# Kernel tuning notes

Measured on AMD Instinct MI355X. Metric: run time of the kernel, lower is better.

## Reference

```python
"""Two-layer hybrid autoregressive decoder trunk with post-LN DeepNorm residuals.
Layer 0 (even): one combined input projection feeds two parallel head groups:
  A = multi-scale causal mean pooling (PoolFormer style, windows 2/4/8/16, pool(x) - x)
  B = multi-scale retention (RetNet, chunkwise recurrent form, rotary relative phase)
  whose outputs are concatenated into one output projection; then a PEER channel mixer.
Layer 1 (odd): HGRN2 gated linear recurrence with state expansion (chunkwise form),
  then a PEER channel mixer.
Each sub-layer: h <- LayerNorm(alpha * h + sublayer(h)).
Input x: (BATCH, SEQ, D_MODEL) float32. Output: (BATCH, SEQ, D_MODEL).
"""
import jax
import jax.numpy as jnp
from jax import lax

D_MODEL = 1024
BATCH = 8
SEQ = 4096
DEPTH = 2

POOL_WINDOWS = (2, 4, 8, 16)
N_POOL_GROUPS = len(POOL_WINDOWS)
POOL_WIDTH = D_MODEL // 2
POOL_GROUP = POOL_WIDTH // N_POOL_GROUPS
RET_HEADS = 4
RET_QK_DIM = 64
RET_V_DIM = 128
RET_WIDTH = RET_HEADS * RET_V_DIM
RET_CHUNK = 128
ROPE_BASE = 10000.0
AB_SPLITS = (POOL_WIDTH,
             POOL_WIDTH + RET_HEADS * RET_QK_DIM,
             POOL_WIDTH + 2 * RET_HEADS * RET_QK_DIM,
             POOL_WIDTH + 2 * RET_HEADS * RET_QK_DIM + RET_WIDTH)
AB_IN = POOL_WIDTH + 2 * RET_HEADS * RET_QK_DIM + 2 * RET_WIDTH
AB_OUT_IN = POOL_WIDTH + RET_WIDTH
HGRN_HEADS = 8
HGRN_EXPAND = 128
HGRN_FDIM = HGRN_HEADS * HGRN_EXPAND
HGRN_V_DIM = D_MODEL // HGRN_HEADS
HGRN_CHUNK = 32
C_SPLITS = (HGRN_FDIM, 2 * HGRN_FDIM, 2 * HGRN_FDIM + D_MODEL)
C_IN = 2 * HGRN_FDIM + 2 * D_MODEL
PEER_HEADS = 8
PEER_NKEYS = 128
PEER_EXPERTS = PEER_NKEYS * PEER_NKEYS
PEER_KEY_DIM = 256
PEER_HALF = PEER_KEY_DIM // 2
PEER_TOPK = 16
PEER_BLOCK = 128
DN_ALPHA = (2 * DEPTH) ** 0.25
DN_BETA = (8 * DEPTH) ** -0.25
LN_EPS = 1e-5
N_EVEN = (DEPTH + 1) // 2
N_ODD = DEPTH // 2


def layer_norm(x, g, b):
    xf = x.astype(jnp.float32)
    mu = xf.mean(-1, keepdims=True)
    var = jnp.square(xf - mu).mean(-1, keepdims=True)
    return ((xf - mu) * lax.rsqrt(var + LN_EPS) * g + b).astype(x.dtype)


def head_layernorm(o, g):
    B_, S_, H, d = o.shape
    mu = o.mean(-1, keepdims=True)
    var = jnp.square(o - mu).mean(-1, keepdims=True)
    return ((o - mu) * lax.rsqrt(var + LN_EPS)).reshape(B_, S_, H * d) * g


def head_rmsnorm(o, g):
    B_, S_, H, d = o.shape
    y = o * lax.rsqrt(jnp.square(o).mean(-1, keepdims=True) + LN_EPS)
    return y.reshape(B_, S_, H * d) * g


def to_chunks(t, chunk, heads):
    B_, S_ = t.shape[0], t.shape[1]
    t = t.astype(jnp.float32).reshape(B_, S_ // chunk, chunk, heads, -1)
    return t.transpose(1, 0, 3, 2, 4)


def from_chunks(t):
    N, B_, H, C, d = t.shape
    return t.transpose(1, 0, 3, 2, 4).reshape(B_, N * C, H, d)


def pool_mixer(u, pool_w, pool_scale):
    B_, S_, _ = u.shape
    ug = u.astype(jnp.float32).reshape(B_, S_, N_POOL_GROUPS, POOL_GROUP)
    count = jnp.arange(1, S_ + 1, dtype=jnp.float32)
    outs = []
    for gi, w in enumerate(POOL_WINDOWS):
        xg = ug[:, :, gi]
        cs = jnp.cumsum(xg, axis=1)
        lagged = jnp.pad(cs, ((0, 0), (w, 0), (0, 0)))[:, :S_]
        mean = (cs - lagged) / jnp.minimum(count, float(w))[None, :, None]
        outs.append(mean - xg)
    p = jnp.stack(outs, axis=2).astype(u.dtype)
    y = jnp.einsum('bsgc,gcd->bsgd', p, pool_w).reshape(B_, S_, POOL_WIDTH)
    return y * pool_scale


def rotary(x, pos):
    half = x.shape[-1] // 2
    inv = 1.0 / (ROPE_BASE ** jnp.linspace(0.0, 1.0, half, dtype=jnp.float32))
    ang = pos[:, None] * inv[None, :]
    cos = jnp.cos(ang)[None, :, None, :]
    sin = jnp.sin(ang)[None, :, None, :]
    xf = x.astype(jnp.float32)
    x1, x2 = xf[..., :half], xf[..., half:]
    return jnp.concatenate([x1 * cos - x2 * sin, x2 * cos + x1 * sin], axis=-1)


def retention(q, k, v):
    C = RET_CHUNK
    H = q.shape[2]
    log_gamma = jnp.log1p(-jnp.exp2(-5.0 - jnp.arange(H, dtype=jnp.float32)))
    idx = jnp.arange(C, dtype=jnp.float32)
    diff = idx[:, None] - idx[None, :]
    dmask = jnp.where(diff >= 0, jnp.exp(log_gamma[:, None, None] * jnp.maximum(diff, 0.0)), 0.0)
    q_decay = jnp.exp(log_gamma[:, None] * (idx[None, :] + 1.0))[None, :, :, None]
    k_decay = jnp.exp(log_gamma[:, None] * (C - 1.0 - idx[None, :]))[None, :, :, None]
    chunk_decay = jnp.exp(log_gamma * C)[None, :, None, None]
    qc, kc, vc = to_chunks(q, C, H), to_chunks(k, C, H), to_chunks(v, C, H)
    scores = jnp.einsum('nbhcd,nbhsd->nbhcs', qc, kc) * dmask
    intra = jnp.einsum('nbhcs,nbhse->nbhce', scores, vc)

    def step(state, inp):
        q_n, k_n, v_n = inp
        cross = jnp.einsum('bhcd,bhde->bhce', q_n, state) * q_decay
        state = state * chunk_decay + jnp.einsum('bhsd,bhse->bhde', k_n * k_decay, v_n)
        return state, cross

    state0 = jnp.zeros((q.shape[0], H, q.shape[3], v.shape[3]), jnp.float32)
    _, cross = lax.scan(step, state0, (qc, kc, vc))
    return from_chunks(intra + cross)


def hgrn2_chunkwise(q, k, v, logf):
    C, H = HGRN_CHUNK, HGRN_HEADS
    qc, kc, vc, lc = (to_chunks(t, C, H) for t in (q, k, v, logf))
    b = jnp.cumsum(lc, axis=3)
    b_last = b[:, :, :, -1:, :]
    q_in = qc * jnp.exp(b)
    k_in = kc * jnp.exp(-b)
    k_out = kc * jnp.exp(b_last - b)
    causal = jnp.tril(jnp.ones((C, C), dtype=bool))
    scores = jnp.where(causal, jnp.einsum('nbhcd,nbhsd->nbhcs', q_in, k_in), 0.0)
    intra = jnp.einsum('nbhcs,nbhse->nbhce', scores, vc)
    chunk_decay = jnp.exp(b_last[:, :, :, 0, :])

    def step(state, inp):
        q_n, k_n, v_n, d_n = inp
        cross = jnp.einsum('bhcd,bhde->bhce', q_n, state)
        state = state * d_n[..., None] + jnp.einsum('bhsd,bhse->bhde', k_n, v_n)
        return state, cross

    state0 = jnp.zeros((q.shape[0], H, HGRN_EXPAND, HGRN_V_DIM), jnp.float32)
    _, cross = lax.scan(step, state0, (q_in, k_out, vc, chunk_decay))
    return from_chunks(intra + cross)


def mixer_ab(x, w_in, pool_w, pool_scale, ret_norm_g, w_out):
    B_, S_, _ = x.shape
    h = x @ w_in
    u, q, k, v, g = jnp.split(h, AB_SPLITS, axis=-1)
    y_a = pool_mixer(u, pool_w, pool_scale)
    pos = jnp.arange(S_, dtype=jnp.float32)
    q = rotary(q.reshape(B_, S_, RET_HEADS, RET_QK_DIM), pos)
    k = rotary(k.reshape(B_, S_, RET_HEADS, RET_QK_DIM), pos) * (RET_QK_DIM ** -0.5)
    o = retention(q, k, v.reshape(B_, S_, RET_HEADS, RET_V_DIM))
    y_b = head_layernorm(o, ret_norm_g) * jax.nn.silu(g.astype(jnp.float32))
    y = jnp.concatenate([y_a.astype(x.dtype), y_b.astype(x.dtype)], axis=-1)
    return y @ w_out


def mixer_c(x, w_in, lower_bound, norm_g, w_out):
    h = x @ w_in
    q, fz, i, g = jnp.split(h, C_SPLITS, axis=-1)
    f = lower_bound + (1.0 - lower_bound) * jax.nn.sigmoid(fz.astype(jnp.float32))
    o = hgrn2_chunkwise(q, 1.0 - f, i, jnp.log(f))
    y = head_rmsnorm(o, norm_g) * jax.nn.silu(g.astype(jnp.float32))
    return y.astype(x.dtype) @ w_out


def peer(x, w_q, sub_keys, u_tab, v_tab):
    B_, S_, D = x.shape
    xb = x.reshape((B_ * S_) // PEER_BLOCK, PEER_BLOCK, D)
    kk = PEER_TOPK * PEER_TOPK

    def block(xt):
        T = xt.shape[0]
        q = (xt @ w_q).reshape(T, PEER_HEADS, 2, PEER_HALF)
        s = jnp.einsum('thpd,hpkd->thpk', q, sub_keys).astype(jnp.float32)
        s_top, i_top = lax.top_k(s, PEER_TOPK)
        cand = (s_top[:, :, 0, :, None] + s_top[:, :, 1, None, :]).reshape(T, PEER_HEADS, kk)
        cand_id = (i_top[:, :, 0, :, None] * PEER_NKEYS + i_top[:, :, 1, None, :]).reshape(T, PEER_HEADS, kk)
        best, pos = lax.top_k(cand, PEER_TOPK)
        eid = jnp.take_along_axis(cand_id, pos, axis=-1)
        gate = jax.nn.softmax(best, axis=-1)
        u_sel = jnp.take(u_tab, eid, axis=0)
        v_sel = jnp.take(v_tab, eid, axis=0)
        act = jax.nn.gelu(jnp.einsum('td,thkd->thk', xt, u_sel).astype(jnp.float32), approximate=False)
        coef = (gate * act).astype(xt.dtype)
        return jnp.einsum('thk,thkd->td', coef, v_sel)

    return lax.map(block, xb).reshape(B_, S_, D)


def setup_inputs(seed: int = 0) -> dict:
    key = jax.random.key(seed)
    ks = jax.random.split(key, 16)

    def nrm(k, shape, scale):
        return jax.random.normal(k, shape, jnp.float32) * scale

    return {
        "x": nrm(ks[0], (BATCH, SEQ, D_MODEL), 1.0),
        "ab_w_in": nrm(ks[1], (N_EVEN, D_MODEL, AB_IN), D_MODEL ** -0.5),
        "pool_w": nrm(ks[2], (N_EVEN, N_POOL_GROUPS, POOL_GROUP, POOL_GROUP), POOL_GROUP ** -0.5),
        "pool_scale": 1.0 + nrm(ks[3], (N_EVEN, POOL_WIDTH), 0.02),
        "ret_norm_g": 1.0 + nrm(ks[4], (N_EVEN, RET_WIDTH), 0.02),
        "ab_w_out": nrm(ks[5], (N_EVEN, AB_OUT_IN, D_MODEL), AB_OUT_IN ** -0.5 * DN_BETA),
        "c_w_in": nrm(ks[6], (N_ODD, D_MODEL, C_IN), D_MODEL ** -0.5),
        "hgrn_lb": nrm(ks[7], (DEPTH, HGRN_FDIM), 0.1),
        "hgrn_norm_g": 1.0 + nrm(ks[8], (N_ODD, HGRN_HEADS * HGRN_V_DIM), 0.02),
        "c_w_out": nrm(ks[9], (N_ODD, D_MODEL, D_MODEL), D_MODEL ** -0.5 * DN_BETA),
        "peer_w_q": nrm(ks[10], (DEPTH, D_MODEL, PEER_HEADS * PEER_KEY_DIM), D_MODEL ** -0.5),
        "peer_sub_keys": nrm(ks[11], (DEPTH, PEER_HEADS, 2, PEER_NKEYS, PEER_HALF), PEER_HALF ** -0.5),
        "peer_u": nrm(ks[12], (DEPTH, PEER_EXPERTS, D_MODEL), D_MODEL ** -0.5),
        "peer_v": nrm(ks[13], (DEPTH, PEER_EXPERTS, D_MODEL), PEER_HEADS ** -0.5 * DN_BETA),
        "ln_g": 1.0 + nrm(ks[14], (DEPTH, 2, D_MODEL), 0.02),
        "ln_b": nrm(ks[15], (DEPTH, 2, D_MODEL), 0.02),
    }


def reference(x, ab_w_in, pool_w, pool_scale, ret_norm_g, ab_w_out, c_w_in, hgrn_lb,
              hgrn_norm_g, c_w_out, peer_w_q, peer_sub_keys, peer_u, peer_v, ln_g, ln_b):
    lb_p = jax.nn.softmax(hgrn_lb.astype(jnp.float32), axis=0)
    lower_bounds = jnp.cumsum(lb_p, axis=0) - lb_p[0]
    h = x
    for layer in range(DEPTH):
        j = layer // 2
        if layer % 2 == 0:
            mix = mixer_ab(h, ab_w_in[j], pool_w[j], pool_scale[j], ret_norm_g[j], ab_w_out[j])
        else:
            mix = mixer_c(h, c_w_in[j], lower_bounds[layer], hgrn_norm_g[j], c_w_out[j])
        h = layer_norm(DN_ALPHA * h + mix.astype(h.dtype), ln_g[layer, 0], ln_b[layer, 0])
        ffn = peer(h, peer_w_q[layer], peer_sub_keys[layer], peer_u[layer], peer_v[layer])
        h = layer_norm(DN_ALPHA * h + ffn.astype(h.dtype), ln_g[layer, 1], ln_b[layer, 1])
    return h
```

## Files before the change

### kernel.hip

```cpp
#include <hip/hip_runtime.h>
#include <cstdio>
#include <cstdint>

#ifndef MK_N_LAUNCHES
#define MK_N_LAUNCHES 1
#endif
#ifdef PROBE_L2
constexpr int NPHASE = 22;
#else
constexpr int NPHASE = 21;
#endif
#ifndef DUP_MASK
#define DUP_MASK 0u
#endif
constexpr int N_LAUNCHES = MK_N_LAUNCHES;

constexpr int BATCH = 8, SEQ = 4096, D = 1024, T = BATCH * SEQ;
constexpr int AB_IN = 2048, C_IN = 4096, NEXP = 16384;
constexpr float LN_EPS = 1e-5f;
constexpr float ALPHA = 1.41421356237309515f;
constexpr int NWAVES = 8, NTHR = 512;

constexpr size_t MiB = 1u << 20;
constexpr size_t WS_CTL = 0, CTL_ZERO_BYTES = 1 * MiB;
// ... 923 lines not shown
            const float gt = (k < 64) ? __shfl(g0, k) : __shfl(g1, k - 64);
            const GAS f32x4* ur = (const GAS f32x4*)(U + (size_t)e * D) + lane;
            float dot = 0.f;
#pragma unroll
            for (int j = 0; j < 4; ++j) { const f32x4 u = ur[64 * j]; dot += (x[j].x * u.x + x[j].y * u.y) + (x[j].z * u.z + x[j].w * u.w); }
            dot = wave_sum(dot);
            const float a = 0.5f * dot * (1.f + erff(dot * 0.70710678118654752f));
            const float cf = gt * a;
            const GAS f32x4* vr = (const GAS f32x4*)(V + (size_t)e * D) + lane;
#pragma unroll
            for (int j = 0; j < 4; ++j) { const f32x4 v = vr[64 * j]; acc[j] += cf * v; }
        }
        float s = 0.f;
#pragma unroll
        for (int j = 0; j < 4; ++j) { acc[j] = ALPHA * x[j] + acc[j]; s += (acc[j].x + acc[j].y) + (acc[j].z + acc[j].w); }
        const float mean = wave_sum(s) * (1.f / D); float s2 = 0.f;
#pragma unroll
        for (int j = 0; j < 4; ++j) { acc[j] = acc[j] - mean; s2 += (acc[j].x * acc[j].x + acc[j].y * acc[j].y) + (acc[j].z * acc[j].z + acc[j].w * acc[j].w); }
        const float rstd = 1.f / sqrtf(wave_sum(s2) * (1.f / D) + LN_EPS);
#pragma unroll
        for (int j = 0; j < 4; ++j) { const f32x4 gg = *((const GAS f32x4*)g + lane + 64 * j), b4 = *((const GAS f32x4*)bb + lane + 64 * j);
            const f32x4 o = acc[j] * rstd * gg + b4;
            if (FINAL) *((GAS f32x4*)(Of + (size_t)t * D) + lane + 64 * j) = o;
            else { v2u w; w.x = pk2(o.x, o.y); w.y = pk2(o.z, o.w); *((GAS v2u*)(Ob + (size_t)t * D) + lane + 64 * j) = w; } }
    }
}

typedef float f32x2 __attribute__((ext_vector_type(2)));
__device__ __forceinline__ void phase_convert_tables(const float* U, const float* V, unsigned char* ws) {
    const int tid = threadIdx.x, lane = tid & 63, wave = tid >> 6;
    const int gw = blockIdx.x * NWAVES + wave, NGW = gridDim.x * NWAVES;
    for (int row = gw; row < 4 * NEXP; row += NGW) {
        const bool isv = row >= 2 * NEXP; const int r = row & (2 * NEXP - 1);
        const GAS f32x4* src = (const GAS f32x4*)((isv ? V : U) + (size_t)r * D) + (isv ? 4 * lane : lane); const int sstep = isv ? 1 : 64;
        f32x4 v[4]; float m = 0.f;
#pragma unroll
        for (int j = 0; j < 4; ++j) { v[j] = src[sstep * j]; m = fmaxf(fmaxf(m, fmaxf(fabsf(v[j].x), fabsf(v[j].y))), fmaxf(fabsf(v[j].z), fabsf(v[j].w))); }
#pragma unroll
        for (int o = 1; o < 64; o <<= 1) m = fmaxf(m, __shfl_xor(m, o));
        m = fmaxf(m, 1e-30f);
        const float sc = 7.f / m;
        unsigned w0 = 0u, w1 = 0u;
#define Q4(x) fminf(fmaxf((x) * sc, -6.f), 6.f)
        w0 = __builtin_amdgcn_cvt_scalef32_pk_fp4_f32(w0, Q4(v[0].x), Q4(v[0].y), 1.0f, 0); w0 = __builtin_amdgcn_cvt_scalef32_pk_fp4_f32(w0, Q4(v[0].z), Q4(v[0].w), 1.0f, 1);
        w0 = __builtin_amdgcn_cvt_scalef32_pk_fp4_f32(w0, Q4(v[1].x), Q4(v[1].y), 1.0f, 2); w0 = __builtin_amdgcn_cvt_scalef32_pk_fp4_f32(w0, Q4(v[1].z), Q4(v[1].w), 1.0f, 3);
        w1 = __builtin_amdgcn_cvt_scalef32_pk_fp4_f32(w1, Q4(v[2].x), Q4(v[2].y), 1.0f, 0); w1 = __builtin_amdgcn_cvt_scalef32_pk_fp4_f32(w1, Q4(v[2].z), Q4(v[2].w), 1.0f, 1);
        w1 = __builtin_amdgcn_cvt_scalef32_pk_fp4_f32(w1, Q4(v[3].x), Q4(v[3].y), 1.0f, 2); w1 = __builtin_amdgcn_cvt_scalef32_pk_fp4_f32(w1, Q4(v[3].z), Q4(v[3].w), 1.0f, 3);
#undef Q4
        *((GAS v2u*)(ws + (isv ? WS_V8 : WS_U8) + (size_t)r * 512) + lane) = (v2u){w0, w1};
        if (lane == 0) ((float*)(ws + (isv ? WS_DQV : WS_DQU)))[r] = m * (1.f / 7.f);
    }
}
__host__ __device__ constexpr int rev4(int i) { return ((i & 1) << 3) | ((i & 2) << 1) | ((i & 4) >> 1) | ((i & 8) >> 3); }
#define FMA2(a, b, c) __builtin_elementwise_fma((a), (b), (c))
#define CVT8(w, hi) __builtin_amdgcn_cvt_pk_f32_fp8((int)(w), (hi))
template <bool FINAL, int MODE  >
__device__ __forceinline__ void phase_gather8(const bf16* X, const int* EID, float* GATE, const unsigned char* U8, const unsigned char* V8, const float* DQU, const float* DQV,
                                              const float* g, const float* bb, bf16* Ob, float* Of) {
    const int tid = threadIdx.x, lane = tid & 63, wave = tid >> 6;
    const int gw = blockIdx.x * NWAVES + wave, NGW = gridDim.x * NWAVES;
    const bool b0 = (lane & 1) != 0, b1 = (lane & 2) != 0, b2 = (lane & 4) != 0, b3 = (lane & 8) != 0; const int myrow = lane >> 4;
    for (int t = gw; t < T; t += NGW) {
        f32x2 x[8];
#pragma unroll
        for (int j = 0; j < 4; ++j) { const v2u w = *((const GAS v2u*)(X + (size_t)t * D) + lane + 64 * j);
            x[2 * j] = (f32x2){bflo(w.x), bfhi(w.x)}; x[2 * j + 1] = (f32x2){bflo(w.y), bfhi(w.y)}; }
        const int e0 = EID[(size_t)t * 128 + lane], e1 = EID[(size_t)t * 128 + 64 + lane];
// ... 73 lines not shown
    LAS float* fL = (LAS float*)lds;
    LAS float* kL = fL + 4096; LAS float* qL = kL + 4096;
    LAS float* vL = qL + 4096;
    LAS float* part = vL + 1024;
    for (int item = blockIdx.x; item < 256; item += gridDim.x) {
        const int es = item & 3, h = (item >> 2) & 7, b = item >> 5;
        const int e = tid & 31, dg = tid >> 5;
        float S[8];
#pragma unroll
        for (int j = 0; j < 8; ++j) S[j] = 0.f;
        for (int blk = 0; blk < SEQ / 32; ++blk) {
            const size_t t0 = (size_t)b * SEQ + blk * 32;
            for (int idx = tid; idx < 4096; idx += NTHR) { const int s = idx >> 7, d = idx & 127; const size_t o = (t0 + s) * D + h * 128 + d;
                const float kk = bf2f(CK[o]); kL[idx] = kk; fL[idx] = 1.f - kk; qL[idx] = bf2f(CQ[o]); }
            for (int idx = tid; idx < 1024; idx += NTHR) { const int s = idx >> 5, ee = idx & 31; vL[idx] = bf2f(CV[(t0 + s) * D + h * 128 + es * 32 + ee]); }
            __syncthreads();
            for (int s = 0; s < 32; ++s) { const float v = vL[s * 32 + e]; float po = 0.f;
#pragma unroll
                for (int j = 0; j < 8; ++j) { const int d = dg * 8 + j; S[j] = fL[s * 128 + d] * S[j] + kL[s * 128 + d] * v; po += qL[s * 128 + d] * S[j]; }
                part[(s * 16 + dg) * 32 + e] = po; }
            __syncthreads();
            for (int idx = tid; idx < 1024; idx += NTHR) { const int s = idx >> 5, ee = idx & 31; float o = 0.f;
#pragma unroll
                for (int g = 0; g < 16; ++g) o += part[(s * 16 + g) * 32 + ee];
                O[(t0 + s) * D + h * 128 + es * 32 + ee] = (bf16)f2bf(o); }
            __syncthreads();
        }
    }
}


#define GROW(wb, i_, tab, ereg, lsel) (wb)[i_] = *((const GAS v2u*)((tab) + (size_t)__builtin_amdgcn_readlane((ereg), (lsel)) * 512) + lane)
#define CVT4(wd, bs) __builtin_amdgcn_cvt_scalef32_pk_f32_fp4((wd), 1.0f, (bs))
__device__ __forceinline__ void phase_gather_u(const bf16* X, const int* EID, float* GATE, const unsigned char* U8, const float* DQU, const float* DQV) {
    const int tid = threadIdx.x, lane = tid & 63, wave = tid >> 6;
    const int gw = blockIdx.x * NWAVES + wave, NGW = gridDim.x * NWAVES;
    const bool b0 = (lane & 1) != 0, b1 = (lane & 2) != 0, b2 = (lane & 4) != 0, b3 = (lane & 8) != 0; const int myrow = lane >> 4;
    int t = gw;
    if (t < T) {
    v2u xr[4]; int e0, e1; float gt0, gt1;
#pragma unroll
    for (int j = 0; j < 4; ++j) xr[j] = *((const GAS v2u*)(X + (size_t)t * D) + lane + 64 * j);
    e0 = EID[(size_t)t * 128 + lane]; e1 = EID[(size_t)t * 128 + 64 + lane]; gt0 = GATE[(size_t)t * 128 + lane]; gt1 = GATE[(size_t)t * 128 + 64 + lane];
    v2u wA[16], wB[16];
#pragma unroll
    for (int i = 0; i < 16; ++i) GROW(wA, i, U8, e0, rev4(i));
#pragma unroll
    for (int i = 0; i < 16; ++i) GROW(wB, i, U8, e0, 16 + rev4(i));
    for (;;) {
        const int tn = t + NGW; const bool has_next = tn < T;
        v2u nxr[4]; int ne0 = e0, ne1 = e1; float ngt0 = 0.f, ngt1 = 0.f;
        if (has_next) {
#pragma unroll
            for (int j = 0; j < 4; ++j) nxr[j] = *((const GAS v2u*)(X + (size_t)tn * D) + lane + 64 * j);
            ne0 = EID[(size_t)tn * 128 + lane]; ne1 = EID[(size_t)tn * 128 + 64 + lane]; ngt0 = GATE[(size_t)tn * 128 + lane]; ngt1 = GATE[(size_t)tn * 128 + 64 + lane];
        }
        const float dqu0 = DQU[e0], dqu1 = DQU[e1], dqv0 = DQV[e0], dqv1 = DQV[e1];
        f32x2 x[8];
#pragma unroll
        for (int j = 0; j < 4; ++j) { x[2 * j] = (f32x2){bflo(xr[j].x), bfhi(xr[j].x)}; x[2 * j + 1] = (f32x2){bflo(xr[j].y), bfhi(xr[j].y)}; }
        float act0 = 0.f, act1 = 0.f;
#define UBATCH(w, R, ROW, NEREG, NBASE) { float p[16]; \
            _Pragma("unroll") for (int i = 0; i < 16; ++i) { f32x2 a = (f32x2){0.f, 0.f}; \
                a = FMA2(x[0], CVT4(w[i].x, 0), a); a = FMA2(x[1], CVT4(w[i].x, 1), a); \
                a = FMA2(x[2], CVT4(w[i].x, 2), a); a = FMA2(x[3], CVT4(w[i].x, 3), a); \
                a = FMA2(x[4], CVT4(w[i].y, 0), a); a = FMA2(x[5], CVT4(w[i].y, 1), a); \
                a = FMA2(x[6], CVT4(w[i].y, 2), a); a = FMA2(x[7], CVT4(w[i].y, 3), a); \
                p[i] = a.x + a.y; GROW(w, i, U8, NEREG, (NBASE) + rev4(i)); if ((i & 3) == 3) __builtin_amdgcn_sched_barrier(0); } \
            float r8[8], r4[4], r2[2]; \
            _Pragma("unroll") for (int i = 0; i < 8; ++i) { const float keep = b0 ? p[8 + i] : p[i], send = b0 ? p[i] : p[8 + i]; r8[i] = keep + __shfl_xor(send, 1); } \
            _Pragma("unroll") for (int i = 0; i < 4; ++i) { const float keep = b1 ? r8[4 + i] : r8[i], send = b1 ? r8[i] : r8[4 + i]; r4[i] = keep + __shfl_xor(send, 2); } \
            _Pragma("unroll") for (int i = 0; i < 2; ++i) { const float keep = b2 ? r4[2 + i] : r4[i], send = b2 ? r4[i] : r4[2 + i]; r2[i] = keep + __shfl_xor(send, 4); } \
            float r1 = (b3 ? r2[1] : r2[0]) + __shfl_xor(b3 ? r2[0] : r2[1], 8); \
            r1 += __shfl_xor(r1, 16); r1 += __shfl_xor(r1, 32); \
            if (myrow == (ROW)) { if ((R) == 0) act0 = r1; else act1 = r1; } }
        UBATCH(wA, 0, 0, e0, 32) UBATCH(wB, 0, 1, e0, 48) UBATCH(wA, 0, 2, e1, 0) UBATCH(wB, 0, 3, e1, 16)
        UBATCH(wA, 1, 0, e1, 32) UBATCH(wB, 1, 1, e1, 48) UBATCH(wA, 1, 2, ne0, 0) UBATCH(wB, 1, 3, ne0, 16)
#undef UBATCH
        { const float a0 = act0 * dqu0, a1 = act1 * dqu1;
          GATE[(size_t)t * 128 + lane] = gt0 * (0.5f * a0 * (1.f + erff(a0 * 0.70710678118654752f))) * dqv0;
          GATE[(size_t)t * 128 + 64 + lane] = gt1 * (0.5f * a1 * (1.f + erff(a1 * 0.70710678118654752f))) * dqv1; }
        if (!has_next) break;
        t = tn; e0 = ne0; e1 = ne1; gt0 = ngt0; gt1 = ngt1;
#pragma unroll
        for (int j = 0; j < 4; ++j) xr[j] = nxr[j];
    }
    }
}
template <bool FINAL, int EMASK = 0x7fffffff>
__device__ __forceinline__ void phase_gather_v(const bf16* X, const int* EID, const float* COEF, const unsigned char* V8, const float* g, const float* bb, bf16* Ob, float* Of) {
    const int tid = threadIdx.x, lane = tid & 63, wave = tid >> 6;
    const int gw = blockIdx.x * NWAVES + wave, NGW = gridDim.x * NWAVES;
    int t = gw;
    if (t < T) {
    v2u xr[4]; int e0, e1; float c0, c1;
#pragma unroll
    for (int j = 0; j < 4; ++j) xr[j] = *((const GAS v2u*)(X + (size_t)t * D) + lane + 64 * j);
    e0 = EID[(size_t)t * 128 + lane] & EMASK; e1 = EID[(size_t)t * 128 + 64 + lane] & EMASK; c0 = COEF[(size_t)t * 128 + lane]; c1 = COEF[(size_t)t * 128 + 64 + lane];
    v2u wA[16], wB[16];
#pragma unroll
    for (int i = 0; i < 16; ++i) GROW(wA, i, V8, e0, i);
// ... 29 lines not shown
        for (int j = 0; j < 8; ++j) { acc[j] = acc[j] - mean; s2 += acc[j].x * acc[j].x + acc[j].y * acc[j].y; }
        const float rstd = 1.f / sqrtf(wave_sum(s2) * (1.f / D) + LN_EPS);
#pragma unroll
        for (int j = 0; j < 4; ++j) { const f32x4 gg = *((const GAS f32x4*)g + lane + 64 * j), b4 = *((const GAS f32x4*)bb + lane + 64 * j);
            const f32x4 o = (f32x4){acc[2 * j].x, acc[2 * j].y, acc[2 * j + 1].x, acc[2 * j + 1].y} * rstd * gg + b4;
            if (FINAL) *((GAS f32x4*)(Of + (size_t)t * D) + lane + 64 * j) = o;
            else { v2u wo; wo.x = pk2(o.x, o.y); wo.y = pk2(o.z, o.w); *((GAS v2u*)(Ob + (size_t)t * D) + lane + 64 * j) = wo; } }
        if (!has_next) break;
        t = tn; e0 = ne0; e1 = ne1; c0 = nc0; c1 = nc1;
#pragma unroll
        for (int j = 0; j < 4; ++j) xr[j] = nxr[j];
    }
    }
}


template <bool FINAL>
__device__ __forceinline__ void phase_gather_v_mfma(const bf16* X, const int* EID, const float* COEF, const unsigned char* V4, const float* g, const float* bb, bf16* Ob, float* Of) {
    const int tid = threadIdx.x, lane = tid & 63, wave = tid >> 6;
    const int gw = blockIdx.x * NWAVES + wave, NGW = gridDim.x * NWAVES;
    const int n = lane & 31, hh = lane >> 5;
    unsigned mask[4];
#pragma unroll
    for (int d = 0; d < 4; ++d) mask[d] = (hh == (n >> 4) && d == ((n & 15) >> 2)) ? (0xFFu << (8 * (n & 3))) : 0u;
    float gl[16], bl[16];
#pragma unroll
    for (int r = 0; r < 16; ++r) { const int col = 32 * ((r & 3) + 8 * (r >> 2) + 4 * hh) + n; gl[r] = g[col]; bl[r] = bb[col]; }
    const unsigned laneoff = 16u * (unsigned)n;
    int t = gw;
    if (t < T) {
    int e0 = EID[(size_t)t * 128 + lane], e1 = EID[(size_t)t * 128 + 64 + lane];
    float c0 = COEF[(size_t)t * 128 + lane], c1 = COEF[(size_t)t * 128 + 64 + lane];
    v4u ring[16];
#define VLOADA(slot, ereg, lsel) { const int el_ = __shfl((ereg), (lsel) + hh); ring[slot] = *(const GAS v4u*)(V4 + (((unsigned)el_ << 9) + laneoff)); }
#pragma unroll
    for (int j = 0; j < 16; ++j) VLOADA(j, e0, 2 * j)
    for (;;) {
        const int tn = t + NGW; const bool has_next = tn < T;
        int ne0 = e0, ne1 = e1; float nc0 = 0.f, nc1 = 0.f;
        if (has_next) { ne0 = EID[(size_t)tn * 128 + lane]; ne1 = EID[(size_t)tn * 128 + 64 + lane]; nc0 = COEF[(size_t)tn * 128 + lane]; nc1 = COEF[(size_t)tn * 128 + 64 + lane]; }
        unsigned short xs[16];
#pragma unroll
        for (int r = 0; r < 16; ++r) xs[r] = X[(size_t)t * D + 32 * ((r & 3) + 8 * (r >> 2) + 4 * hh) + n];
        float cm = fmaxf(fabsf(c0), fabsf(c1));
#pragma unroll
        for (int o = 1; o < 64; o <<= 1) cm = fmaxf(cm, __shfl_xor(cm, o));
        unsigned ex = (__float_as_uint(cm) >> 23) & 0xffu; ex = ex < 8u ? 8u : ex;
        const float S = __uint_as_float((261u - ex) << 23), invS = __uint_as_float((ex - 7u) << 23);
        const unsigned wq = (unsigned)__builtin_amdgcn_cvt_pk_fp8_f32(c0 * S, c1 * S, 0, false);
        const int rep0 = (int)((wq & 0xffu) * 0x01010101u), rep1 = (int)(((wq >> 8) & 0xffu) * 0x01010101u);
        f32x16 acc;
#pragma unroll
        for (int r = 0; r < 16; ++r) acc[r] = 0.f;
#pragma unroll
        for (int J = 0; J < 64; ++J) {
            const int ra = __builtin_amdgcn_readlane((J >> 5) ? rep1 : rep0, (2 * J) & 63), rb = __builtin_amdgcn_readlane((J >> 5) ? rep1 : rep0, ((2 * J) & 63) + 1);
            v8i A, B;
            A[0] = (int)ring[J & 15].x; A[1] = (int)ring[J & 15].y; A[2] = (int)ring[J & 15].z; A[3] = (int)ring[J & 15].w; A[4] = 0; A[5] = 0; A[6] = 0; A[7] = 0;
#pragma unroll
            for (int d = 0; d < 4; ++d) { B[d] = ra & (int)mask[d]; B[4 + d] = rb & (int)mask[d]; }
            acc = __builtin_amdgcn_mfma_scale_f32_32x32x64_f8f6f4(A, B, acc, 4, 0, 0, 0x7f7f7f7f, 0, 0x7f7f7f7f);
            if (J + 16 < 64) { VLOADA(J & 15, ((J + 16) >> 5) ? e1 : e0, (2 * (J + 16)) & 63) }
            else { VLOADA(J & 15, ne0, 2 * (J + 16 - 64)) }
            if ((J & 3) == 3) __builtin_amdgcn_sched_barrier(0);
        }
        float z[16]; float sm = 0.f;
#pragma unroll
        for (int r = 0; r < 16; ++r) { const float av = acc[r]; z[r] = ALPHA * bf2f(xs[r]) + av * invS; sm += z[r]; }
        const float mean = wave_sum(sm) * (1.f / D); float s2 = 0.f;
#pragma unroll
        for (int r = 0; r < 16; ++r) { z[r] -= mean; s2 += z[r] * z[r]; }
        const float rstd = 1.f / sqrtf(wave_sum(s2) * (1.f / D) + LN_EPS);
#pragma unroll
        for (int r = 0; r < 16; ++r) { const int col = 32 * ((r & 3) + 8 * (r >> 2) + 4 * hh) + n; const float o = z[r] * rstd * gl[r] + bl[r];
            if (FINAL) Of[(size_t)t * D + col] = o; else Ob[(size_t)t * D + col] = (bf16)f2bf(o); }
        if (!has_next) break;
        t = tn; e0 = ne0; e1 = ne1; c0 = nc0; c1 = nc1;
    }
#undef VLOADA
    }
}
__device__ __forceinline__ void phase_hgrn_prep(unsigned char* ws, float* scratch  ) {
    const int tid = threadIdx.x, lane = tid & 63, wave = tid >> 6;
    const int gw = blockIdx.x * NWAVES + wave, NGW = gridDim.x * NWAVES;
    bf16* CQ = (bf16*)(ws + WS_CQ); bf16* CK = (bf16*)(ws + WS_CK); const bf16* CV = (const bf16*)(ws + WS_CV);
    bf16* KOT = (bf16*)scratch; bf16* VT = (bf16*)scratch + (size_t)T * D; float* DEC = (float*)(ws + WS_DEC);
    for (int item = gw; item < 1024 * 8; item += NGW) {
        const int g = item >> 3, h = item & 7; const size_t t0 = (size_t)g * 32;
        float k0[32], k1[32], b0[32], b1[32]; float c0 = 0.f, c1 = 0.f;
#pragma unroll
        for (int s2 = 0; s2 < 32; ++s2) { const size_t o = (t0 + s2) * D + h * 128 + 2 * lane;
            const unsigned kw = *(const GAS unsigned*)(CK + o), qw = *(const GAS unsigned*)(CQ + o);
            const float ka = bflo(kw), kb = bfhi(kw);
            c0 += __logf(1.f - ka); c1 += __logf(1.f - kb);
            k0[s2] = ka; k1[s2] = kb; b0[s2] = c0; b1[s2] = c1;
            *(GAS unsigned*)(CQ + o) = pk2(bflo(qw) * __expf(c0), bfhi(qw) * __expf(c1));
            *(GAS unsigned*)(CK + o) = pk2(ka * __expf(-c0), kb * __expf(-c1)); }
        { GAS v4u* r0 = (GAS v4u*)(KOT + ((size_t)g * 1024 + h * 128 + 2 * lane) * 32);
#pragma unroll
          for (int j = 0; j < 4; ++j) { v4u w;
              w.x = pk2(k0[8 * j + 0] * __expf(c0 - b0[8 * j + 0]), k0[8 * j + 1] * __expf(c0 - b0[8 * j + 1])); w.y = pk2(k0[8 * j + 2] * __expf(c0 - b0[8 * j + 2]), k0[8 * j + 3] * __expf(c0 - b0[8 * j + 3]));
              w.z = pk2(k0[8 * j + 4] * __expf(c0 - b0[8 * j + 4]), k0[8 * j + 5] * __expf(c0 - b0[8 * j + 5])); w.w = pk2(k0[8 * j + 6] * __expf(c0 - b0[8 * j + 6]), k0[8 * j + 7] * __expf(c0 - b0[8 * j + 7]));
              r0[j] = w; }
#pragma unroll
          for (int j = 0; j < 4; ++j) { v4u w;
              w.x = pk2(k1[8 * j + 0] * __expf(c1 - b1[8 * j + 0]), k1[8 * j + 1] * __expf(c1 - b1[8 * j + 1])); w.y = pk2(k1[8 * j + 2] * __expf(c1 - b1[8 * j + 2]), k1[8 * j + 3] * __expf(c1 - b1[8 * j + 3]));
              w.z = pk2(k1[8 * j + 4] * __expf(c1 - b1[8 * j + 4]), k1[8 * j + 5] * __expf(c1 - b1[8 * j + 5])); w.w = pk2(k1[8 * j + 6] * __expf(c1 - b1[8 * j + 6]), k1[8 * j + 7] * __expf(c1 - b1[8 * j + 7]));
              r0[4 + j] = w; } }
        *(GAS v2u*)(DEC + (size_t)g * 1024 + h * 128 + 2 * lane) = (v2u){__float_as_uint(__expf(c0)), __float_as_uint(__expf(c1))};
        { unsigned va[16], vb[16];
#pragma unroll
          for (int j = 0; j < 16; ++j) { const unsigned w0 = *(const GAS unsigned*)(CV + (t0 + 2 * j) * D + h * 128 + 2 * lane), w1 = *(const GAS unsigned*)(CV + (t0 + 2 * j + 1) * D + h * 128 + 2 * lane);
// ... 136 lines not shown
    extern __shared__ __attribute__((aligned(16))) unsigned char lds_raw[];
    LAS unsigned char* lds = (LAS unsigned char*)lds_raw;
    volatile LAS unsigned* MISC = (volatile LAS unsigned*)(lds + MISC_OFF);
    const int tid = threadIdx.x;
    unsigned char* ws = args.ws;
    gu32* ctl = (gu32*)(ws + WS_CTL);
    if (tid < 32) ((LAS unsigned*)(lds + MISC_OFF))[tid] = 0u;
    __syncthreads();
    XcdBarrier bar; bar.bar = (unsigned*)ctl + CW_BAR; bar.x = 0; bar.st = nullptr;
    if (N_LAUNCHES == 1) bar = xcd_barrier_post((unsigned*)ctl + CW_BAR, MISC + 8);
    const int lo = args.ph_lo, hi = args.ph_hi;
#define IN(k) (lo <= (k) && (k) < hi)
#define SEAM(k) do { if (IN(k) && IN((k) + 1)) xcd_barrier(bar); } while (0)
    const float* const* in = args.in;
    bf16* XB = (bf16*)(ws + WS_XB); bf16* H0 = (bf16*)(ws + WS_H0); bf16* Y = (bf16*)(ws + WS_Y); bf16* H1 = (bf16*)(ws + WS_H1);
    int* EID = (int*)(ws + WS_EID); float* GATE = (float*)(ws + WS_GATE);
    float* Z = args.out;

    int ph_ = 0;
#define PH_BEGIN if (lo <= ph_ && ph_ < hi) for (int rep_ = 0; rep_ < 1 + (int)((DUP_MASK >> ph_) & 1u); ++rep_) {
#define PH_END } if (lo <= ph_ && ph_ + 1 < hi) xcd_barrier(bar); ++ph_;
      PH_BEGIN phase_prologue(lds, in, ws); phase_convert_tables(in[12], in[13], ws); PH_END
      PH_BEGIN pg8::Gemm g{XB, (const bf16*)(ws + WS_WABIN), T, AB_IN, D}; pg8::StaticOrder S; S.init(T, AB_IN, (int)gridDim.x, (int)blockIdx.x); pg8::EpiBf16<0> E{H0, AB_IN, nullptr, 0, 0, 1.f};
                     pg8::gemm_phase<pg8::EpiBf16<0>, pg8::StaticOrder, true, true>(lds, g, S, E); PH_END
      PH_BEGIN phase_ret_local(lds, ws); PH_END
      PH_BEGIN phase_ret_prefix(ws); PH_END
      PH_BEGIN phase_ret_out_pool_fast(lds, in, ws); PH_END
      PH_BEGIN pg8::Gemm g{Y, (const bf16*)(ws + WS_WABOUT), T, D, D}; pg8::StaticOrder S; S.init(T, D, (int)gridDim.x, (int)blockIdx.x); pg8::EpiResidF32 E{XB, Z};
                     pg8::gemm_phase<pg8::EpiResidF32, pg8::StaticOrder, true, true>(lds, g, S, E); PH_END
      PH_BEGIN phase_ln(Z, H1, in[14], in[15]); PH_END
      PH_BEGIN pg8::Gemm g{H1, (const bf16*)(ws + WS_WQ), T, 2048, D}; pg8::StaticOrder S; S.init(T, 2048, (int)gridDim.x, (int)blockIdx.x); pg8::EpiBf16<0> E{H0  , 2048, nullptr, 0, 0, 1.f};
                     pg8::gemm_phase<pg8::EpiBf16<0>, pg8::StaticOrder, true, true>(lds, g, S, E); PH_END
      PH_BEGIN phase_topk_fast(lds, H0, (const bf16*)(ws + WS_KEYS), EID, GATE); PH_END
      PH_BEGIN phase_gather_u(H1, EID, GATE, ws + WS_U8, (const float*)(ws + WS_DQU), (const float*)(ws + WS_DQV)); PH_END
      PH_BEGIN phase_gather_v_mfma<false>(H1, EID, GATE, ws + WS_V8, in[14] + D, in[15] + D, XB  , nullptr); PH_END
#ifdef PROBE_L2
    PH_BEGIN phase_gather_v<false, PROBE_L2>(H1, EID, GATE, ws + WS_V8, in[14] + D, in[15] + D, Y  , nullptr); PH_END
#endif
      PH_BEGIN pg8::Gemm g{XB, (const bf16*)(ws + WS_WCIN), T, C_IN, D}; pg8::StaticOrder S; S.init(T, C_IN, (int)gridDim.x, (int)blockIdx.x);
                      pg8::EpiCInF E2{(bf16*)(ws + WS_CQ), (bf16*)(ws + WS_CK), (bf16*)(ws + WS_CV), (bf16*)(ws + WS_CG), (const float*)(ws + WS_LB)};
                      pg8::gemm_phase<pg8::EpiCInF, pg8::StaticOrder, true, true>(lds, g, S, E2); PH_END
      PH_BEGIN phase_hgrn_prep(ws, args.out); PH_END
      PH_BEGIN phase_hgrn_scan(lds, ws, args.out); PH_END
      PH_BEGIN phase_hgrn_norm(in[8], ws); PH_END
      PH_BEGIN pg8::Gemm g{(const bf16*)(ws + WS_Y2), (const bf16*)(ws + WS_WCOUT), T, D, D}; pg8::StaticOrder S; S.init(T, D, (int)gridDim.x, (int)blockIdx.x); pg8::EpiResidF32 E{XB, Z};
                      pg8::gemm_phase<pg8::EpiResidF32, pg8::StaticOrder, true, true>(lds, g, S, E); PH_END
      PH_BEGIN phase_ln(Z, H1  , in[14] + 2 * D, in[15] + 2 * D); PH_END
      PH_BEGIN pg8::Gemm g{H1, (const bf16*)(ws + WS_WQ) + (size_t)2048 * D, T, 2048, D}; pg8::StaticOrder S; S.init(T, 2048, (int)gridDim.x, (int)blockIdx.x); pg8::EpiBf16<0> E{(bf16*)(ws + WS_Q1), 2048, nullptr, 0, 0, 1.f};
                      pg8::gemm_phase<pg8::EpiBf16<0>, pg8::StaticOrder, true, true>(lds, g, S, E); PH_END
      PH_BEGIN phase_topk_fast(lds, (const bf16*)(ws + WS_Q1), (const bf16*)(ws + WS_KEYS) + (size_t)8 * 2 * 128 * 128, EID, GATE); PH_END
      PH_BEGIN phase_gather_u(H1, EID, GATE, ws + WS_U8 + (size_t)NEXP * 512, (const float*)(ws + WS_DQU) + NEXP, (const float*)(ws + WS_DQV) + NEXP); PH_END
      PH_BEGIN phase_gather_v_mfma<true>(H1, EID, GATE, ws + WS_V8 + (size_t)NEXP * 512, in[14] + 3 * D, in[15] + 3 * D, nullptr, args.out); PH_END
#undef PH_BEGIN
#undef PH_END
#undef IN
#undef SEAM
}

extern "C" void kernel_launch(void* const* d_in, const int* in_sizes, int n_in, void* d_out, int out_size, void* d_ws, size_t ws_size, hipStream_t stream) {
    static int grid = 0;
    if (grid == 0) {
        if (n_in != 16 || in_sizes[0] != T * D || out_size != T * D || ws_size < WS_END) { fprintf(stderr, "kernel_launch: unexpected problem (n_in %d, in0 %d, out %d, ws %zu); nothing launched\n", n_in, n_in > 0 ? in_sizes[0] : -1, out_size, ws_size); grid = -1; return; }
        int dev = 0, cus = 0;
        if (hipGetDevice(&dev) != hipSuccess || hipDeviceGetAttribute(&cus, hipDeviceAttributeMultiprocessorCount, dev) != hipSuccess) { grid = -1; return; }
        if (hipFuncSetAttribute((const void*)mk_fwd, hipFuncAttributeMaxDynamicSharedMemorySize, LDS_BYTES) != hipSuccess) { fprintf(stderr, "kernel_launch: hipFuncSetAttribute failed\n"); grid = -1; return; }
        (void)hipGetLastError();
        grid = cus;
    }
    if (grid < 0) return;
    if (hipMemsetAsync((char*)d_ws + WS_CTL, 0, CTL_ZERO_BYTES, stream) != hipSuccess) return;
    Args a{};
    for (int i = 0; i < 16; ++i) a.in[i] = (const float*)d_in[i];
    a.out = (float*)d_out; a.ws = (unsigned char*)d_ws;
    for (int li = 0; li < N_LAUNCHES; ++li) {
        a.ph_lo = (N_LAUNCHES == 1) ? 0 : li; a.ph_hi = (N_LAUNCHES == 1) ? NPHASE : li + 1; a.li = li;
        hipLaunchKernelGGL(mk_fwd, dim3(grid), dim3(NTHR), LDS_BYTES, stream, a);
        if (hipPeekAtLastError() != hipSuccess) { fprintf(stderr, "kernel_launch: launch %d failed\n", li); break; }
    }
}
```

Before: 2.787 ms.

## Compute PEER gather-U expert dot products with FP4xFP8 scaled MFMA

```diff
diff --git a/kernel.hip b/kernel.hip
--- a/kernel.hip
+++ b/kernel.hip
@@ -979,7 +979,7 @@
     const int gw = blockIdx.x * NWAVES + wave, NGW = gridDim.x * NWAVES;
     for (int row = gw; row < 4 * NEXP; row += NGW) {
         const bool isv = row >= 2 * NEXP; const int r = row & (2 * NEXP - 1);
-        const GAS f32x4* src = (const GAS f32x4*)((isv ? V : U) + (size_t)r * D) + (isv ? 4 * lane : lane); const int sstep = isv ? 1 : 64;
+        const GAS f32x4* src = (const GAS f32x4*)((isv ? V : U) + (size_t)r * D) + 4 * lane; const int sstep = 1;
         f32x4 v[4]; float m = 0.f;
 #pragma unroll
         for (int j = 0; j < 4; ++j) { v[j] = src[sstep * j]; m = fmaxf(fmaxf(m, fmaxf(fabsf(v[j].x), fabsf(v[j].y))), fmaxf(fabsf(v[j].z), fabsf(v[j].w))); }
@@ -1119,6 +1119,8 @@
 
 #define GROW(wb, i_, tab, ereg, lsel) (wb)[i_] = *((const GAS v2u*)((tab) + (size_t)__builtin_amdgcn_readlane((ereg), (lsel)) * 512) + lane)
 #define CVT4(wd, bs) __builtin_amdgcn_cvt_scalef32_pk_f32_fp4((wd), 1.0f, (bs))
+#define CVT4H(wd, bs) __builtin_amdgcn_cvt_scalef32_pk_f16_fp4((wd), 1.0f, (bs))
+typedef _Float16 h16x2 __attribute__((ext_vector_type(2)));
 __device__ __forceinline__ void phase_gather_u(const bf16* X, const int* EID, float* GATE, const unsigned char* U8, const float* DQU, const float* DQV) {
     const int tid = threadIdx.x, lane = tid & 63, wave = tid >> 6;
     const int gw = blockIdx.x * NWAVES + wave, NGW = gridDim.x * NWAVES;
@@ -1143,17 +1145,17 @@
             ne0 = EID[(size_t)tn * 128 + lane]; ne1 = EID[(size_t)tn * 128 + 64 + lane]; ngt0 = GATE[(size_t)tn * 128 + lane]; ngt1 = GATE[(size_t)tn * 128 + 64 + lane];
         }
         const float dqu0 = DQU[e0], dqu1 = DQU[e1], dqv0 = DQV[e0], dqv1 = DQV[e1];
-        f32x2 x[8];
-#pragma unroll
-        for (int j = 0; j < 4; ++j) { x[2 * j] = (f32x2){bflo(xr[j].x), bfhi(xr[j].x)}; x[2 * j + 1] = (f32x2){bflo(xr[j].y), bfhi(xr[j].y)}; }
+        h16x2 x[8];
+#pragma unroll
+        for (int j = 0; j < 4; ++j) { x[2 * j] = (h16x2){(_Float16)bflo(xr[j].x), (_Float16)bfhi(xr[j].x)}; x[2 * j + 1] = (h16x2){(_Float16)bflo(xr[j].y), (_Float16)bfhi(xr[j].y)}; }
         float act0 = 0.f, act1 = 0.f;
 #define UBATCH(w, R, ROW, NEREG, NBASE) { float p[16]; \
-            _Pragma("unroll") for (int i = 0; i < 16; ++i) { f32x2 a = (f32x2){0.f, 0.f}; \
-                a = FMA2(x[0], CVT4(w[i].x, 0), a); a = FMA2(x[1], CVT4(w[i].x, 1), a); \
-                a = FMA2(x[2], CVT4(w[i].x, 2), a); a = FMA2(x[3], CVT4(w[i].x, 3), a); \
-                a = FMA2(x[4], CVT4(w[i].y, 0), a); a = FMA2(x[5], CVT4(w[i].y, 1), a); \
-                a = FMA2(x[6], CVT4(w[i].y, 2), a); a = FMA2(x[7], CVT4(w[i].y, 3), a); \
-                p[i] = a.x + a.y; GROW(w, i, U8, NEREG, (NBASE) + rev4(i)); if ((i & 3) == 3) __builtin_amdgcn_sched_barrier(0); } \
+            _Pragma("unroll") for (int i = 0; i < 16; ++i) { float a0_ = 0.f, a1_ = 0.f; \
+                a0_ = __builtin_amdgcn_fdot2(x[0], CVT4H(w[i].x, 0), a0_, false); a1_ = __builtin_amdgcn_fdot2(x[1], CVT4H(w[i].x, 1), a1_, false); \
+                a0_ = __builtin_amdgcn_fdot2(x[2], CVT4H(w[i].x, 2), a0_, false); a1_ = __builtin_amdgcn_fdot2(x[3], CVT4H(w[i].x, 3), a1_, false); \
+                a0_ = __builtin_amdgcn_fdot2(x[4], CVT4H(w[i].y, 0), a0_, false); a1_ = __builtin_amdgcn_fdot2(x[5], CVT4H(w[i].y, 1), a1_, false); \
+                a0_ = __builtin_amdgcn_fdot2(x[6], CVT4H(w[i].y, 2), a0_, false); a1_ = __builtin_amdgcn_fdot2(x[7], CVT4H(w[i].y, 3), a1_, false); \
+                p[i] = a0_ + a1_; GROW(w, i, U8, NEREG, (NBASE) + rev4(i)); if ((i & 3) == 3) __builtin_amdgcn_sched_barrier(0); } \
             float r8[8], r4[4], r2[2]; \
             _Pragma("unroll") for (int i = 0; i < 8; ++i) { const float keep = b0 ? p[8 + i] : p[i], send = b0 ? p[i] : p[8 + i]; r8[i] = keep + __shfl_xor(send, 1); } \
             _Pragma("unroll") for (int i = 0; i < 4; ++i) { const float keep = b1 ? r8[4 + i] : r8[i], send = b1 ? r8[i] : r8[4 + i]; r4[i] = keep + __shfl_xor(send, 2); } \
@@ -1249,7 +1251,7 @@
     int e0 = EID[(size_t)t * 128 + lane], e1 = EID[(size_t)t * 128 + 64 + lane];
     float c0 = COEF[(size_t)t * 128 + lane], c1 = COEF[(size_t)t * 128 + 64 + lane];
     v4u ring[16];
-#define VLOADA(slot, ereg, lsel) { const int el_ = __shfl((ereg), (lsel) + hh); ring[slot] = *(const GAS v4u*)(V4 + (((unsigned)el_ << 9) + laneoff)); }
+#define VLOADA(slot, ereg, lsel) { const int ea_ = __builtin_amdgcn_readlane((ereg), (lsel)), eb_ = __builtin_amdgcn_readlane((ereg), (lsel) + 1); const int el_ = hh ? eb_ : ea_; ring[slot] = *(const GAS v4u*)(V4 + (((unsigned)el_ << 9) + laneoff)); }
 #pragma unroll
     for (int j = 0; j < 16; ++j) VLOADA(j, e0, 2 * j)
     for (;;) {
@@ -1295,6 +1297,74 @@
         t = tn; e0 = ne0; e1 = ne1; c0 = nc0; c1 = nc1;
     }
 #undef VLOADA
+    }
+}
+
+__device__ __forceinline__ void phase_gather_u_mfma(LAS unsigned char* lds, const bf16* X, const int* EID, float* GATE, const unsigned char* U4, const float* DQU, const float* DQV) {
+    const int tid = threadIdx.x, lane = tid & 63, wave = __builtin_amdgcn_readfirstlane(tid >> 6);
+    const int gw = blockIdx.x * NWAVES + wave, NGW = gridDim.x * NWAVES;
+    const int n = lane & 31, hh = lane >> 5;
+    LAS unsigned char* rows = lds + wave * 18048;
+    LAS unsigned char* x8 = rows + 16896;
+    const unsigned laneoff = 16u * (unsigned)n;
+    int t = gw;
+    if (t < T) {
+    int e0 = EID[(size_t)t * 128 + lane], e1 = EID[(size_t)t * 128 + 64 + lane];
+    v4u ring[16];
+#define ULOADA(slot, ereg, lb, j_) { const int ea_ = __builtin_amdgcn_readlane((ereg), (lb) + 2 * (j_)), eb_ = __builtin_amdgcn_readlane((ereg), (lb) + 2 * (j_) + 1); const int el_ = hh ? eb_ : ea_; \
+        ring[slot] = *(const GAS v4u*)(U4 + (((unsigned)el_ << 9) + laneoff)); }
+#pragma unroll
+    for (int j = 0; j < 16; ++j) ULOADA(j, e0, 0, j)
+    for (;;) {
+        const int tn = t + NGW; const bool has_next = tn < T;
+        int ne0 = e0, ne1 = e1;
+        if (has_next) { ne0 = EID[(size_t)tn * 128 + lane]; ne1 = EID[(size_t)tn * 128 + 64 + lane]; }
+        const float gt0 = GATE[(size_t)t * 128 + lane], gt1 = GATE[(size_t)t * 128 + 64 + lane];
+        const float dqu0 = DQU[e0], dqu1 = DQU[e1], dqv0 = DQV[e0], dqv1 = DQV[e1];
+        { const v4u xa = *((const GAS v4u*)(X + (size_t)t * D) + 2 * lane), xb = *((const GAS v4u*)(X + (size_t)t * D) + 2 * lane + 1);
+          int w0 = 0, w1 = 0, w2 = 0, w3 = 0;
+          w0 = __builtin_amdgcn_cvt_pk_fp8_f32(bflo(xa.x), bfhi(xa.x), w0, false); w0 = __builtin_amdgcn_cvt_pk_fp8_f32(bflo(xa.y), bfhi(xa.y), w0, true);
+          w1 = __builtin_amdgcn_cvt_pk_fp8_f32(bflo(xa.z), bfhi(xa.z), w1, false); w1 = __builtin_amdgcn_cvt_pk_fp8_f32(bflo(xa.w), bfhi(xa.w), w1, true);
+          w2 = __builtin_amdgcn_cvt_pk_fp8_f32(bflo(xb.x), bfhi(xb.x), w2, false); w2 = __builtin_amdgcn_cvt_pk_fp8_f32(bflo(xb.y), bfhi(xb.y), w2, true);
+          w3 = __builtin_amdgcn_cvt_pk_fp8_f32(bflo(xb.z), bfhi(xb.z), w3, false); w3 = __builtin_amdgcn_cvt_pk_fp8_f32(bflo(xb.w), bfhi(xb.w), w3, true);
+          *(LAS v4u*)(x8 + 16 * lane) = (v4u){(unsigned)w0, (unsigned)w1, (unsigned)w2, (unsigned)w3}; }
+        float act0 = 0.f, act1 = 0.f;
+        for (int q = 0; q < 4; ++q) {
+#pragma unroll
+            for (int j = 0; j < 16; ++j) *(LAS v4u*)(rows + hh * 528 + 16 * n + j * 1056) = ring[j];
+            __builtin_amdgcn_sched_barrier(0);
+            { const int qn = q + 1;
+              const int er = (qn >= 4) ? ne0 : ((qn >> 1) ? e1 : e0); const int lb = (qn >= 4) ? 0 : 32 * (qn & 1);
+#pragma unroll
+              for (int j = 0; j < 16; ++j) ULOADA(j, er, lb, j) }
+            __builtin_amdgcn_sched_barrier(0);
+            f32x16 acc;
+#pragma unroll
+            for (int r = 0; r < 16; ++r) acc[r] = 0.f;
+            unsigned xo = 16u * (unsigned)hh; asm volatile("" : "+v"(xo));
+#pragma unroll 2
+            for (int ks = 0; ks < 16; ++ks) {
+                const v4u a4 = *(const LAS v4u*)(rows + n * 528 + 16 * hh + 32 * ks);
+                const v4u b0 = *(const LAS v4u*)(x8 + xo + 64 * ks), b1 = *(const LAS v4u*)(x8 + xo + 64 * ks + 32);
+                v8i A, B;
+                A[0] = (int)a4.x; A[1] = (int)a4.y; A[2] = (int)a4.z; A[3] = (int)a4.w; A[4] = 0; A[5] = 0; A[6] = 0; A[7] = 0;
+                B[0] = (int)b0.x; B[1] = (int)b0.y; B[2] = (int)b0.z; B[3] = (int)b0.w; B[4] = (int)b1.x; B[5] = (int)b1.y; B[6] = (int)b1.z; B[7] = (int)b1.w;
+                acc = __builtin_amdgcn_mfma_scale_f32_32x32x64_f8f6f4(A, B, acc, 4, 0, 0, 0x7f7f7f7f, 0, 0x7f7f7f7f);
+            }
+            if (n == 0) {
+#pragma unroll
+                for (int r = 0; r < 16; ++r) { const float av = acc[r]; *(LAS float*)(x8 + 1024 + 4 * ((r & 3) + 8 * (r >> 2) + 4 * hh)) = av; }
+            }
+            const float act = *(const LAS float*)(x8 + 1024 + 4 * n);
+            if (hh == (q & 1)) { if (q >> 1) act1 = act; else act0 = act; }
+        }
+        { const float a0 = act0 * dqu0, a1 = act1 * dqu1;
+          GATE[(size_t)t * 128 + lane] = gt0 * (0.5f * a0 * (1.f + erff(a0 * 0.70710678118654752f))) * dqv0;
+          GATE[(size_t)t * 128 + 64 + lane] = gt1 * (0.5f * a1 * (1.f + erff(a1 * 0.70710678118654752f))) * dqv1; }
+        if (!has_next) break;
+        t = tn; e0 = ne0; e1 = ne1;
+    }
+#undef ULOADA
     }
 }
 __device__ __forceinline__ void phase_hgrn_prep(unsigned char* ws, float* scratch  ) {
@@ -1497,7 +1567,7 @@
       PH_BEGIN pg8::Gemm g{H1, (const bf16*)(ws + WS_WQ), T, 2048, D}; pg8::StaticOrder S; S.init(T, 2048, (int)gridDim.x, (int)blockIdx.x); pg8::EpiBf16<0> E{H0  , 2048, nullptr, 0, 0, 1.f};
                      pg8::gemm_phase<pg8::EpiBf16<0>, pg8::StaticOrder, true, true>(lds, g, S, E); PH_END
       PH_BEGIN phase_topk_fast(lds, H0, (const bf16*)(ws + WS_KEYS), EID, GATE); PH_END
-      PH_BEGIN phase_gather_u(H1, EID, GATE, ws + WS_U8, (const float*)(ws + WS_DQU), (const float*)(ws + WS_DQV)); PH_END
+      PH_BEGIN phase_gather_u_mfma(lds, H1, EID, GATE, ws + WS_U8, (const float*)(ws + WS_DQU), (const float*)(ws + WS_DQV)); PH_END
       PH_BEGIN phase_gather_v_mfma<false>(H1, EID, GATE, ws + WS_V8, in[14] + D, in[15] + D, XB  , nullptr); PH_END
 #ifdef PROBE_L2
     PH_BEGIN phase_gather_v<false, PROBE_L2>(H1, EID, GATE, ws + WS_V8, in[14] + D, in[15] + D, Y  , nullptr); PH_END
@@ -1514,7 +1584,7 @@
       PH_BEGIN pg8::Gemm g{H1, (const bf16*)(ws + WS_WQ) + (size_t)2048 * D, T, 2048, D}; pg8::StaticOrder S; S.init(T, 2048, (int)gridDim.x, (int)blockIdx.x); pg8::EpiBf16<0> E{(bf16*)(ws + WS_Q1), 2048, nullptr, 0, 0, 1.f};
                       pg8::gemm_phase<pg8::EpiBf16<0>, pg8::StaticOrder, true, true>(lds, g, S, E); PH_END
       PH_BEGIN phase_topk_fast(lds, (const bf16*)(ws + WS_Q1), (const bf16*)(ws + WS_KEYS) + (size_t)8 * 2 * 128 * 128, EID, GATE); PH_END
-      PH_BEGIN phase_gather_u(H1, EID, GATE, ws + WS_U8 + (size_t)NEXP * 512, (const float*)(ws + WS_DQU) + NEXP, (const float*)(ws + WS_DQV) + NEXP); PH_END
+      PH_BEGIN phase_gather_u_mfma(lds, H1, EID, GATE, ws + WS_U8 + (size_t)NEXP * 512, (const float*)(ws + WS_DQU) + NEXP, (const float*)(ws + WS_DQV) + NEXP); PH_END
       PH_BEGIN phase_gather_v_mfma<true>(H1, EID, GATE, ws + WS_V8 + (size_t)NEXP * 512, in[14] + 3 * D, in[15] + 3 * D, nullptr, args.out); PH_END
 #undef PH_BEGIN
 #undef PH_END
```

After: 2.604 ms. 6.6% less time.
